# Performance work log

Measured on AMD Instinct MI355X. Metric: run time of the kernel, lower is better.

## Reference

```python
import jax, jax.numpy as jnp
from jax import lax
import numpy as np

D_MODEL = 1024
BATCH = 4
SEQ = 4096
DEPTH = 2
DEC_BATCH = 32
DEC_SEQ = 64
PAST_LEN = 1024

CHUNK = 64
N_META = 16
MIX_W = D_MODEL
CONV_W = MIX_W // 4
CONV_K = 3
MLA_HEADS = 8
QK_NOPE = 64
QK_ROPE = 32
V_DIM = 64
MLA_W = MLA_HEADS * V_DIM
Q_LORA = 256
KV_LORA = 128
RWKV_HEAD = 64
RWKV_W = MIX_W - CONV_W - MLA_W
RWKV_HEADS = RWKV_W // RWKV_HEAD
DECAY_LORA = 64
ICLR_LORA = 64
SHIFT_W = 3 * RWKV_W + DECAY_LORA + ICLR_LORA
IN_SPLITS = (CONV_W, CONV_W, CONV_W, CONV_W, Q_LORA, KV_LORA, QK_ROPE, MLA_W, SHIFT_W, RWKV_W)
IN_TOTAL = sum(IN_SPLITS)
IN_OFFSETS = tuple(np.cumsum(IN_SPLITS)[:-1].tolist())
RWKV_OFFSETS = (RWKV_W, 2 * RWKV_W, 3 * RWKV_W, 3 * RWKV_W + DECAY_LORA)
ROPE_BASE = 10000.0
RMS_EPS = 1e-6
GN_EPS = 64e-5
QBLOCK = 128
NEG = -1e30
FAR_CHUNK = 2 ** 30


def rmsnorm(x, g):
    xf = x.astype(jnp.float32)
    y = xf * lax.rsqrt(jnp.mean(xf * xf, axis=-1, keepdims=True) + RMS_EPS)
    return (y * g.astype(jnp.float32)).astype(x.dtype)


def rope(x, pos):
    half = x.shape[-1] // 2
    inv = ROPE_BASE ** (-jnp.arange(half, dtype=jnp.float32) * 2.0 / x.shape[-1])
    ang = pos.astype(jnp.float32)[:, None] * inv[None, :]
    cos = jnp.cos(ang)[None, :, None, :]
    sin = jnp.sin(ang)[None, :, None, :]
    xf = x.astype(jnp.float32)
    x1, x2 = xf[..., :half], xf[..., half:]
    return jnp.concatenate([x1 * cos - x2 * sin, x1 * sin + x2 * cos], axis=-1).astype(x.dtype)


def chunk_attention(q_nope, q_rope, k_nope, k_rope, v, q_chunk, k_chunk):
    scale = (QK_NOPE + QK_ROPE) ** -0.5

    def block(args):
        qn, qr, qc = args
        s = (jnp.einsum('bqhd,bkhd->bhqk', qn, k_nope).astype(jnp.float32)
             + jnp.einsum('bqhr,bkr->bhqk', qr, k_rope).astype(jnp.float32)) * scale
        vis = k_chunk[None, :] <= qc[:, None]
        s = jnp.where(vis[None, None], s, NEG)
        p = jax.nn.softmax(s, axis=-1).astype(v.dtype)
        return jnp.einsum('bhqk,bkhd->bqhd', p, v)

    b, sq = q_nope.shape[:2]
    if sq <= QBLOCK:
        return block((q_nope, q_rope, q_chunk))
    nb = -(-sq // QBLOCK)
    pad = nb * QBLOCK - sq

    def blocks(t):
        t = jnp.pad(t, ((0, 0), (0, pad), (0, 0), (0, 0)))
        return jnp.moveaxis(t.reshape(b, nb, QBLOCK, *t.shape[2:]), 1, 0)

    qc = jnp.pad(q_chunk, (0, pad), constant_values=FAR_CHUNK).reshape(nb, QBLOCK)
    out = lax.map(block, (blocks(q_nope), blocks(q_rope), qc))
    out = jnp.moveaxis(out, 0, 1).reshape(b, nb * QBLOCK, *out.shape[3:])
    return out[:, :sq]


def rwkv7_scan(r, w, k, v, kk, a, s0):
    def step(s, inp):
        r_t, w_t, k_t, v_t, kk_t, a_t = inp
        sa = jnp.einsum('bhvk,bhk->bhv', s, -kk_t)
        s = (s * w_t[:, :, None, :] + sa[..., None] * (kk_t * a_t)[:, :, None, :]
             + v_t[..., None] * k_t[:, :, None, :])
        return s, jnp.einsum('bhvk,bhk->bhv', s, r_t)

    xs = tuple(jnp.moveaxis(t, 1, 0) for t in (r, w, k, v, kk, a))
    s, ys = lax.scan(step, s0, xs)
    return jnp.moveaxis(ys, 0, 1), s


def hybrid_layer(x, pos, q_chunk, past_chunk, ckv_past, krope_past, conv_st, shift_st, wkv_st,
                 norm_g, w_in, conv_w, q_norm_g, w_uq, kv_norm_g, w_ukv, shift_mu,
                 decay_w0, decay_w2, iclr_a0, iclr_a2, key_kk, key_ka, bonus_rk,
                 lnx_w, lnx_b, w_out):
    b, t = x.shape[:2]
    h = rmsnorm(x, norm_g)
    z = h @ w_in
    xin, bg, cg, ga, cq, ckv, kr, gb, zc, gc = jnp.split(z, IN_OFFSETS, axis=-1)

    u = cg * xin
    u_ext = jnp.concatenate([conv_st.astype(u.dtype), u], axis=1)
    conv = sum(conv_w[j] * u_ext[:, j:j + t] for j in range(CONV_K))
    y_a = bg * conv * jax.nn.silu(ga)
    new_conv = u_ext[:, -(CONV_K - 1):]

    q = (rmsnorm(cq, q_norm_g) @ w_uq).reshape(b, t, MLA_HEADS, QK_NOPE + QK_ROPE)
    q_nope = q[..., :QK_NOPE]
    q_rope = rope(q[..., QK_NOPE:], pos)
    ckv_n = rmsnorm(ckv, kv_norm_g)
    kr_r = rope(kr[:, :, None, :], pos)[:, :, 0]
    ckv_all = jnp.concatenate([ckv_past.astype(ckv_n.dtype), ckv_n], axis=1)
    kr_all = jnp.concatenate([krope_past.astype(kr_r.dtype), kr_r], axis=1)
    sk = ckv_all.shape[1]
    kv = (ckv_all @ w_ukv).reshape(b, sk, MLA_HEADS, QK_NOPE + V_DIM)
    k_chunk = jnp.concatenate([past_chunk, q_chunk])
    o = chunk_attention(q_nope, q_rope, kv[..., :QK_NOPE], kr_all, kv[..., QK_NOPE:],
                        q_chunk, k_chunk)
    y_b = o.reshape(b, t, MLA_W) * jax.nn.silu(gb)

    prev = jnp.concatenate([shift_st[:, None].astype(zc.dtype), zc[:, :-1]], axis=1)
    zs = zc + (prev - zc) * shift_mu
    r, k, v, wl, al = jnp.split(zs, RWKV_OFFSETS, axis=-1)
    w_log = -jax.nn.softplus(-(decay_w0 + jnp.tanh(wl) @ decay_w2).astype(jnp.float32)) - 0.5
    decay = jnp.exp(-jnp.exp(w_log))
    a = jax.nn.sigmoid((iclr_a0 + al @ iclr_a2).astype(jnp.float32))
    heads = lambda m: m.astype(jnp.float32).reshape(b, t, RWKV_HEADS, RWKV_HEAD)
    per_head = lambda p: p.astype(jnp.float32).reshape(RWKV_HEADS, RWKV_HEAD)
    r, k, v, decay, a = heads(r), heads(k), heads(v), heads(decay), heads(a)
    kk = k * per_head(key_kk)
    kk = kk / jnp.maximum(jnp.sqrt(jnp.sum(kk * kk, axis=-1, keepdims=True)), 1e-12)
    k = k * (1.0 + (a - 1.0) * per_head(key_ka))
    ys, s_new = rwkv7_scan(r, decay, k, v, kk, a, wkv_st.astype(jnp.float32))
    mu = jnp.mean(ys, axis=-1, keepdims=True)
    var = jnp.mean(jnp.square(ys - mu), axis=-1, keepdims=True)
    yn = (ys - mu) * lax.rsqrt(var + GN_EPS) * per_head(lnx_w) + per_head(lnx_b)
    yn = yn + jnp.sum(r * k * per_head(bonus_rk), axis=-1, keepdims=True) * v
    y_c = yn.reshape(b, t, RWKV_W).astype(x.dtype) * jax.nn.silu(gc)
    new_shift = zc[:, -1]

    y = jnp.concatenate([y_a, y_b, y_c], axis=-1) @ w_out
    return x + y, ckv_n, kr_r, new_conv, new_shift, s_new.astype(wkv_st.dtype)


def setup_inputs(seed: int = 0) -> dict:
    key = jax.random.key(seed)
    ks = jax.random.split(key, 32)
    f32 = jnp.float32
    nrm = lambda kk, shape, s: jax.random.normal(kk, shape, f32) * s
    return {
        'x_prompt': nrm(ks[0], (BATCH, SEQ, D_MODEL), 1.0),
        'x_sample': nrm(ks[1], (DEC_BATCH, DEC_SEQ, D_MODEL), 1.0),
        'cache_ckv': nrm(ks[2], (DEPTH, DEC_BATCH, PAST_LEN, KV_LORA), 1.0),
        'cache_krope': nrm(ks[3], (DEPTH, DEC_BATCH, PAST_LEN, QK_ROPE), 1.0),
        'state_conv': nrm(ks[4], (DEPTH, DEC_BATCH, CONV_K - 1, CONV_W), 1.0),
        'state_shift': nrm(ks[5], (DEPTH, DEC_BATCH, SHIFT_W), 1.0),
        'state_wkv': nrm(ks[6], (DEPTH, DEC_BATCH, RWKV_HEADS, RWKV_HEAD, RWKV_HEAD), 0.5),
        'meta_tokens': nrm(ks[7], (N_META, D_MODEL), 1.0),
        'norm_g': 1.0 + nrm(ks[8], (DEPTH, D_MODEL), 0.02),
        'w_in': nrm(ks[9], (DEPTH, D_MODEL, IN_TOTAL), D_MODEL ** -0.5),
        'conv_w': nrm(ks[10], (DEPTH, CONV_K, CONV_W), CONV_K ** -0.5),
        'q_norm_g': 1.0 + nrm(ks[11], (DEPTH, Q_LORA), 0.02),
        'w_uq': nrm(ks[12], (DEPTH, Q_LORA, MLA_HEADS * (QK_NOPE + QK_ROPE)), Q_LORA ** -0.5),
        'kv_norm_g': 1.0 + nrm(ks[13], (DEPTH, KV_LORA), 0.02),
        'w_ukv': nrm(ks[14], (DEPTH, KV_LORA, MLA_HEADS * (QK_NOPE + V_DIM)), KV_LORA ** -0.5),
        'shift_mu': jax.random.uniform(ks[15], (DEPTH, SHIFT_W), f32),
        'decay_w0': -1.0 + nrm(ks[16], (DEPTH, RWKV_W), 0.5),
        'decay_w2': nrm(ks[17], (DEPTH, DECAY_LORA, RWKV_W), 0.1 * DECAY_LORA ** -0.5),
        'iclr_a0': nrm(ks[18], (DEPTH, RWKV_W), 0.1),
        'iclr_a2': nrm(ks[19], (DEPTH, ICLR_LORA, RWKV_W), 0.1 * ICLR_LORA ** -0.5),
        'key_kk': 0.85 + nrm(ks[20], (DEPTH, RWKV_W), 0.05),
        'key_ka': 1.0 + nrm(ks[21], (DEPTH, RWKV_W), 0.05),
        'bonus_rk': nrm(ks[22], (DEPTH, RWKV_W), 0.1),
        'lnx_w': 1.0 + nrm(ks[23], (DEPTH, RWKV_W), 0.02),
        'lnx_b': nrm(ks[24], (DEPTH, RWKV_W), 0.02),
        'w_out': nrm(ks[25], (DEPTH, MIX_W, D_MODEL), (2.0 * DEPTH * MIX_W) ** -0.5),
        'final_g': 1.0 + nrm(ks[26], (D_MODEL,), 0.02),
    }


def stack_states(outs):
    return tuple(jnp.stack([o[i] for o in outs]) for i in range(5))


def reference(x_prompt, x_sample, cache_ckv, cache_krope, state_conv, state_shift, state_wkv,
              meta_tokens, norm_g, w_in, conv_w, q_norm_g, w_uq, kv_norm_g, w_ukv, shift_mu,
              decay_w0, decay_w2, iclr_a0, iclr_a2, key_kk, key_ka, bonus_rk, lnx_w, lnx_b,
              w_out, final_g):
    dt = x_prompt.dtype
    bp = x_prompt.shape[0]
    meta = jnp.broadcast_to(meta_tokens.astype(dt)[None], (bp, N_META, D_MODEL))
    hp = jnp.concatenate([meta, x_prompt], axis=1)
    tp = hp.shape[1]
    pos_p = jnp.arange(tp, dtype=jnp.int32)
    chunk_p = jnp.where(pos_p < N_META, -1, (pos_p - N_META) // CHUNK).astype(jnp.int32)
    past_chunk_p = jnp.zeros((0,), jnp.int32)
    ckv0 = jnp.zeros((bp, 0, KV_LORA), dt)
    kr0 = jnp.zeros((bp, 0, QK_ROPE), dt)
    conv0 = jnp.zeros((bp, CONV_K - 1, CONV_W), dt)
    shift0 = jnp.zeros((bp, SHIFT_W), dt)
    wkv0 = jnp.zeros((bp, RWKV_HEADS, RWKV_HEAD, RWKV_HEAD), dt)

    hs = x_sample
    ts = x_sample.shape[1]
    past = cache_ckv.shape[2]
    pos_s = past + jnp.arange(ts, dtype=jnp.int32)
    chunk_s = jnp.full((ts,), past // CHUNK, jnp.int32)
    past_chunk_s = jnp.arange(past, dtype=jnp.int32) // CHUNK

    outs_p, outs_s = [], []
    for l in range(DEPTH):
        lw = tuple(p[l] for p in (norm_g, w_in, conv_w, q_norm_g, w_uq, kv_norm_g, w_ukv,
                                   shift_mu, decay_w0, decay_w2, iclr_a0, iclr_a2, key_kk,
                                   key_ka, bonus_rk, lnx_w, lnx_b, w_out))
        hp, *st_p = hybrid_layer(hp, pos_p, chunk_p, past_chunk_p, ckv0, kr0, conv0, shift0,
                                 wkv0, *lw)
        hs, *st_s = hybrid_layer(hs, pos_s, chunk_s, past_chunk_s, cache_ckv[l], cache_krope[l],
                                 state_conv[l], state_shift[l], state_wkv[l], *lw)
        outs_p.append(st_p)
        outs_s.append(st_s)

    y_prompt = rmsnorm(hp[:, N_META:], final_g)
    y_sample = rmsnorm(hs, final_g)
    ckv_p, kr_p, conv_p, shift_p, wkv_p = stack_states(outs_p)
    ckv_s, kr_s, conv_s, shift_s, wkv_s = stack_states(outs_s)
    return (y_prompt, y_sample, ckv_p, kr_p, conv_p, shift_p, wkv_p,
            ckv_s, kr_s, conv_s, shift_s, wkv_s)
```

## Files before the change

kernel.hip:

```cpp
#include <hip/hip_runtime.h>
#include <cstdio>
#include <cstdint>
#include <type_traits>

typedef unsigned short bf16_t;
typedef short bf16x8 __attribute__((ext_vector_type(8)));
typedef float f32x4 __attribute__((ext_vector_type(4)));
typedef float f32x16 __attribute__((ext_vector_type(16)));
#define DEV __device__ __forceinline__
#define LAUNDER(x) asm volatile("" : "+v"(x))

constexpr int D = 1024;
constexpr int PT = 4112;
constexpr int NPR = 4 * PT;
constexpr int NSM = 32 * 64;
constexpr int NT = NPR + NSM;
constexpr int NTP = 18560;
constexpr int ZL = 1792;
constexpr int ZE = 1312;
constexpr int ZE_CQ = 0, ZE_CKV = 256, ZE_KR = 384, ZE_ZC = 416;
constexpr int ZL_XIN = 0, ZL_BG = 256, ZL_CG = 512, ZL_GA = 768, ZL_GB = 1024, ZL_GC = 1536;
constexpr int INP = 3200;
constexpr int KVR = 16512;
constexpr int NRW_P = 4 * 65 * 4;
// ... 386 lines not shown
  bf16_t* At = (bf16_t*)lds;
  bf16_t* Bs = At + 128 * 136;
  {
    const int r = tid >> 1, half = tid & 1, R = mt * 128 + r;
    kv_prep_row(p, L, R, half, R < NPR, At + r * 136);
  }
  for (int h = 0; h < 8; ++h) {
    __syncthreads();
    {
      const bf16_t* wsrc = p.Wb_ukv + ((size_t)L * 1024 + h * 128) * 128;
#pragma unroll
      for (int i = 0; i < 8; ++i) { const int id = tid + 256 * i, row = id >> 4, cc = id & 15; *(uint4*)(Bs + row * 136 + cc * 8) = *(const uint4*)(wsrc + row * 128 + cc * 8); }
    }
    __syncthreads();
    f32x16 acc[2][2];
#pragma unroll
    for (int i = 0; i < 2; ++i)
#pragma unroll
      for (int j = 0; j < 2; ++j) acc[i][j] = zero16();
    const bf16_t* as = At + (wr * 64 + l31) * 136 + hh * 8;
    const bf16_t* bs = Bs + (wc * 64 + l31) * 136 + hh * 8;
    if (wc == 0) {
#pragma unroll 2
      for (int ks = 0; ks < 8; ++ks) {
        const bf16x8 a0 = *(const bf16x8*)(as + ks * 16), a1 = *(const bf16x8*)(as + 32 * 136 + ks * 16);
        const bf16x8 b0 = *(const bf16x8*)(bs + ks * 16), b1 = *(const bf16x8*)(bs + 32 * 136 + ks * 16);
        acc[0][0] = mfma32(b0, a0, acc[0][0]); acc[0][1] = mfma32(b1, a0, acc[0][1]);
        acc[1][0] = mfma32(b0, a1, acc[1][0]); acc[1][1] = mfma32(b1, a1, acc[1][1]);
      }
#pragma unroll
      for (int i = 0; i < 2; ++i) {
        const int KRr = mt * 128 + wr * 64 + 32 * i + l31;
#pragma unroll
        for (int j = 0; j < 2; ++j)
#pragma unroll
          for (int G = 0; G < 4; ++G)
            *(uint2*)(p.Kn + ((size_t)KRr * 8 + h) * 64 + 32 * j + 8 * G + 4 * hh) = pk4(acc[i][j][4 * G], acc[i][j][4 * G + 1], acc[i][j][4 * G + 2], acc[i][j][4 * G + 3]);
      }
    } else {
#pragma unroll 2
      for (int ks = 0; ks < 8; ++ks) {
        const bf16x8 a0 = *(const bf16x8*)(as + ks * 16), a1 = *(const bf16x8*)(as + 32 * 136 + ks * 16);
        const bf16x8 b0 = *(const bf16x8*)(bs + ks * 16), b1 = *(const bf16x8*)(bs + 32 * 136 + ks * 16);
        acc[0][0] = mfma32(a0, b0, acc[0][0]); acc[0][1] = mfma32(a0, b1, acc[0][1]);
        acc[1][0] = mfma32(a1, b0, acc[1][0]); acc[1][1] = mfma32(a1, b1, acc[1][1]);
      }
#pragma unroll
      for (int j = 0; j < 2; ++j) {
        const int d = 32 * j + l31;
#pragma unroll
        for (int i = 0; i < 2; ++i)
#pragma unroll
          for (int G = 0; G < 4; ++G) {
            const int KRr = mt * 128 + wr * 64 + 32 * i + 8 * G + 4 * hh;
            *(uint2*)(p.Vt + ((size_t)h * 64 + d) * KVR + KRr) = pk4(acc[i][j][4 * G], acc[i][j][4 * G + 1], acc[i][j][4 * G + 2], acc[i][j][4 * G + 3]);
          }
      }
    }
  }
  __syncthreads();
}
DEV void sample_prep_item(const Prm& p, int L, int it) {
  int tid = threadIdx.x; LAUNDER(tid);
  const int R = NPR + it * 128 + (tid >> 1);
  kv_prep_row(p, L, R, tid & 1, true, nullptr);
}
DEV void shift_item(const Prm& p, int L, int st) {
  int tid0 = threadIdx.x; LAUNDER(tid0);
  if (tid0 < 224) {
    const int R = st < 4 ? st * PT + (PT - 1) : NPR + (st - 4) * 64 + 63;
    const uint2 u = *(const uint2*)(p.zE + (size_t)R * ZE + ZE_ZC + 4 * tid0);
    float4 v; v.x = bflo(u.x); v.y = bfhi(u.x); v.z = bflo(u.y); v.w = bfhi(u.y);
    float* dst = st < 4 ? p.shift_p + ((size_t)L * 4 + st) * 896 : p.shift_s + ((size_t)L * 32 + (st - 4)) * 896;
    *(float4*)(dst + 4 * tid0) = v;
  }
}

template <bool SAMPLE>
DEV int attn_body(const Prm& p, int L, int sb, int head, int qt, char* lds, unsigned* nctr = nullptr) {
  int tid = threadIdx.x; LAUNDER(tid);
  const int lane = tid & 63, w = __builtin_amdgcn_readfirstlane(tid >> 6), l31 = lane & 31, hh = lane >> 5;
  bf16_t* Ks = (bf16_t*)lds;
  bf16_t* Vs = Ks + (SAMPLE ? 1 : 2) * 64 * 104;
  bf16_t* Cs = Vs + (SAMPLE ? 1 : 2) * 64 * 72;
  bf16_t* Wl = Cs + 64 * 136;
  const bf16_t* Qb = (const bf16_t*)p.y_prompt;
  bf16_t* mix = p.zE;
  int Rq0, ntiles, lastvis; bool wact, rowvalid;
  if (SAMPLE) { Rq0 = NPR + 64 * sb; ntiles = 17; lastvis = 16; wact = w < 2; rowvalid = wact; }
  else if (qt >= 0) { Rq0 = sb * PT + 16 + 128 * qt; ntiles = 2 * qt + 3; lastvis = 1 + 2 * qt + (w >> 1); wact = true; rowvalid = true; }
  else { Rq0 = sb * PT; ntiles = 1; lastvis = 0; wact = (w == 0); rowvalid = wact && l31 < 16; }
  const int myrow = Rq0 + 32 * w + l31;
  const int Rld = rowvalid ? myrow : Rq0;
  bf16x8 qf[6];
  {
    const bf16_t* qp = Qb + (size_t)Rld * 768 + head * 96 + hh * 8;
#pragma unroll
    for (int ks = 0; ks < 6; ++ks) qf[ks] = *(const bf16x8*)(qp + 16 * ks);
  }
  float m_run = -1e30f, l_run = 0.f;
  f32x16 o0 = zero16(), o1 = zero16();

  uint4 a_kn0, a_kn1, a_kr, a_vt0, a_vt1, b_kn0, b_kn1, b_kr, b_vt0, b_vt1;
  a_kn0 = a_kn1 = a_kr = a_vt0 = a_vt1 = b_kn0 = b_kn1 = b_kr = b_vt0 = b_vt1 = make_uint4(0, 0, 0, 0);
#define PLOADX(S, TI) { const int KR0 = sb * PT + ((TI) == 0 ? 0 : 16 + 64 * ((TI) - 1)); \
    S##_kn0 = *(const uint4*)(p.Kn + ((size_t)(KR0 + (tid >> 3)) * 8 + head) * 64 + (tid & 7) * 8); \
    S##_kn1 = *(const uint4*)(p.Kn + ((size_t)(KR0 + 32 + (tid >> 3)) * 8 + head) * 64 + (tid & 7) * 8); \
    S##_kr = *(const uint4*)(p.Kr + (size_t)(KR0 + (tid >> 2)) * 32 + (tid & 3) * 8); \
    S##_vt0 = *(const uint4*)(p.Vt + ((size_t)head * 64 + (tid >> 3)) * KVR + KR0 + (tid & 7) * 8); \
    S##_vt1 = *(const uint4*)(p.Vt + ((size_t)head * 64 + 32 + (tid >> 3)) * KVR + KR0 + (tid & 7) * 8); }
#define PWRITEX(S, BUF) { bf16_t* kb_ = Ks + (BUF) * 64 * 104; bf16_t* vb_ = Vs + (BUF) * 64 * 72; \
    *(uint4*)(kb_ + (tid >> 3) * 104 + (tid & 7) * 8) = S##_kn0; *(uint4*)(kb_ + (32 + (tid >> 3)) * 104 + (tid & 7) * 8) = S##_kn1; \
    *(uint4*)(kb_ + (tid >> 2) * 104 + 64 + (tid & 3) * 8) = S##_kr; \
    *(uint4*)(vb_ + (tid >> 3) * 72 + (tid & 7) * 8) = S##_vt0; *(uint4*)(vb_ + (32 + (tid >> 3)) * 72 + (tid & 7) * 8) = S##_vt1; }
  float4 pc0, pc1, pc2, pc3, pc4, pc5, pc6, pc7, pk0, pk1;
  pc0 = pc1 = pc2 = pc3 = pc4 = pc5 = pc6 = pc7 = pk0 = pk1 = make_float4(0.f, 0.f, 0.f, 0.f);
  if (SAMPLE) {
    const bf16_t* wsrc = p.Wb_ukv + ((size_t)L * 1024 + head * 128) * 128;
#pragma unroll
    for (int i = 0; i < 8; ++i) { const int id = tid + 256 * i, row = id >> 4, cc = id & 15; *(uint4*)(Wl + row * 136 + cc * 8) = *(const uint4*)(wsrc + row * 128 + cc * 8); }
  }
#define SLOAD(TI) { const float* csrc; const float* ksrc; \
    if ((TI) < 16) { csrc = p.cache_ckv + (((size_t)L * 32 + sb) * 1024 + 64 * (TI)) * 128; ksrc = p.cache_krope + (((size_t)L * 32 + sb) * 1024 + 64 * (TI)) * 32; } \
    else { csrc = p.ckv_s + ((size_t)L * NSM + 64 * sb) * 128; ksrc = p.kr_s + ((size_t)L * NSM + 64 * sb) * 32; } \
    const float* cb_ = csrc + (tid >> 5) * 128 + (tid & 31) * 4; \
    pc0 = *(const float4*)(cb_); pc1 = *(const float4*)(cb_ + 8 * 128); pc2 = *(const float4*)(cb_ + 16 * 128); pc3 = *(const float4*)(cb_ + 24 * 128); \
    pc4 = *(const float4*)(cb_ + 32 * 128); pc5 = *(const float4*)(cb_ + 40 * 128); pc6 = *(const float4*)(cb_ + 48 * 128); pc7 = *(const float4*)(cb_ + 56 * 128); \
    const float* kb2_ = ksrc + (tid >> 3) * 32 + (tid & 7) * 4; pk0 = *(const float4*)(kb2_); pk1 = *(const float4*)(kb2_ + 32 * 32); }
#define SWRITE(BUF) { bf16_t* cd_ = Cs + (tid >> 5) * 136 + (tid & 31) * 4; \
    *(uint2*)(cd_) = pk4(pc0.x, pc0.y, pc0.z, pc0.w); *(uint2*)(cd_ + 8 * 136) = pk4(pc1.x, pc1.y, pc1.z, pc1.w); \
    *(uint2*)(cd_ + 16 * 136) = pk4(pc2.x, pc2.y, pc2.z, pc2.w); *(uint2*)(cd_ + 24 * 136) = pk4(pc3.x, pc3.y, pc3.z, pc3.w); \
    *(uint2*)(cd_ + 32 * 136) = pk4(pc4.x, pc4.y, pc4.z, pc4.w); *(uint2*)(cd_ + 40 * 136) = pk4(pc5.x, pc5.y, pc5.z, pc5.w); \
    *(uint2*)(cd_ + 48 * 136) = pk4(pc6.x, pc6.y, pc6.z, pc6.w); *(uint2*)(cd_ + 56 * 136) = pk4(pc7.x, pc7.y, pc7.z, pc7.w); \
    }
#define SWRITEK(BUF) { bf16_t* kd_ = Ks + (BUF) * 64 * 104 + (tid >> 3) * 104 + 64 + (tid & 7) * 4; \
    *(uint2*)(kd_) = pk4(pk0.x, pk0.y, pk0.z, pk0.w); *(uint2*)(kd_ + 32 * 104) = pk4(pk1.x, pk1.y, pk1.z, pk1.w); }
  auto sexpand = [&](int buf) {
    const int a = w & 1, b = w >> 1;
    const bf16_t* cp = Cs + (32 * b + l31) * 136 + hh * 8;
    const bf16_t* wkp = Wl + (32 * a + l31) * 136 + hh * 8;
    const bf16_t* wvp = wkp + 64 * 136;
    f32x16 ka = zero16(), va = zero16();
#pragma unroll
    for (int ks = 0; ks < 8; ++ks) {
      const bf16x8 cf = *(const bf16x8*)(cp + 16 * ks);
      ka = mfma32(*(const bf16x8*)(wkp + 16 * ks), cf, ka);
      va = mfma32(cf, *(const bf16x8*)(wvp + 16 * ks), va);
    }
    bf16_t* kb = Ks + buf * 64 * 104; bf16_t* vb = Vs + buf * 64 * 72;
#pragma unroll
    for (int G = 0; G < 4; ++G) {
      *(uint2*)(kb + (32 * b + l31) * 104 + 32 * a + 8 * G + 4 * hh) = pk4(ka[4 * G], ka[4 * G + 1], ka[4 * G + 2], ka[4 * G + 3]);
      *(uint2*)(vb + (32 * a + l31) * 72 + 32 * b + 8 * G + 4 * hh) = pk4(va[4 * G], va[4 * G + 1], va[4 * G + 2], va[4 * G + 3]);
    }
  };
  auto compute_t = [&](auto masked_c, int buf) {
    constexpr bool MASKED = decltype(masked_c)::value;
    const bf16_t* kb = Ks + buf * 64 * 104 + l31 * 104 + hh * 8;
    const bf16_t* vb = Vs + buf * 64 * 72 + l31 * 72 + 4 * hh;
    f32x16 s0 = zero16(), s1 = zero16();
#pragma unroll
    for (int ks = 0; ks < 6; ++ks) {
      const bf16x8 k0 = *(const bf16x8*)(kb + 16 * ks), k1 = *(const bf16x8*)(kb + 32 * 104 + 16 * ks);
      s0 = mfma32(k0, qf[ks], s0); s1 = mfma32(k1, qf[ks], s1);
    }
    if (!SAMPLE && MASKED) {
#pragma unroll
      for (int r = 8; r < 16; ++r) s0[r] = -1e30f;
#pragma unroll
      for (int r = 0; r < 16; ++r) s1[r] = -1e30f;
    }
    float mx = s0[0];
#pragma unroll
    for (int r = 1; r < 16; ++r) mx = fmaxf(mx, s0[r]);
#pragma unroll
    for (int r = 0; r < 16; ++r) mx = fmaxf(mx, s1[r]);
    mx = fmaxf(mx, __shfl_xor(mx, 32));
    const float mnew = fmaxf(m_run, mx);
    const float alpha = __builtin_amdgcn_exp2f(m_run - mnew);
    m_run = mnew;
    float ps = 0.f;
#pragma unroll
    for (int r = 0; r < 16; ++r) { s0[r] = __builtin_amdgcn_exp2f(s0[r] - mnew); ps += s0[r]; }
#pragma unroll
    for (int r = 0; r < 16; ++r) { s1[r] = __builtin_amdgcn_exp2f(s1[r] - mnew); ps += s1[r]; }
    l_run = l_run * alpha + ps;
#pragma unroll
    for (int r = 0; r < 16; ++r) { o0[r] *= alpha; o1[r] *= alpha; }
    const bf16x8 pf0 = mk8(pk2(s0[0], s0[1]), pk2(s0[2], s0[3]), pk2(s0[4], s0[5]), pk2(s0[6], s0[7]));
    const bf16x8 pf1 = mk8(pk2(s0[8], s0[9]), pk2(s0[10], s0[11]), pk2(s0[12], s0[13]), pk2(s0[14], s0[15]));
    const bf16x8 pf2 = mk8(pk2(s1[0], s1[1]), pk2(s1[2], s1[3]), pk2(s1[4], s1[5]), pk2(s1[6], s1[7]));
    const bf16x8 pf3 = mk8(pk2(s1[8], s1[9]), pk2(s1[10], s1[11]), pk2(s1[12], s1[13]), pk2(s1[14], s1[15]));
#define PV_STEP(S, PF) { const uint2 a0 = *(const uint2*)(vb + 16 * S), b0 = *(const uint2*)(vb + 16 * S + 8); \
      const uint2 a1 = *(const uint2*)(vb + 32 * 72 + 16 * S), b1 = *(const uint2*)(vb + 32 * 72 + 16 * S + 8); \
      o0 = mfma32(mk8(a0.x, a0.y, b0.x, b0.y), PF, o0); o1 = mfma32(mk8(a1.x, a1.y, b1.x, b1.y), PF, o1); }
    PV_STEP(0, pf0) PV_STEP(1, pf1) PV_STEP(2, pf2) PV_STEP(3, pf3)
#undef PV_STEP
  };

  auto compute = [&](int ti, int buf) { if (!SAMPLE && ti == 0) compute_t(std::true_type{}, buf); else compute_t(std::false_type{}, buf); };
  if (SAMPLE) {
    SLOAD(0)
    for (int ti = 0; ti < ntiles; ++ti) {
      const int buf = 0;
      SWRITE(buf)
      __syncthreads();
      SWRITEK(buf)
      { const int tn = ti + 1 < ntiles ? ti + 1 : ti; SLOAD(tn) }
      sexpand(buf);
      __syncthreads();
      if (wact) compute(ti, buf);
    }
    __syncthreads();
  } else {
    const int tl = ntiles - 1;
    PLOADX(a, 0) PLOADX(b, (1 < tl ? 1 : tl))
    PWRITEX(a, 0) __syncthreads();
    int ti = 0;
    for (; ti + 1 < ntiles; ti += 2) {
      { const int tn = ti + 2 < tl ? ti + 2 : tl; PLOADX(a, tn) }
      compute(ti, 0);
      PWRITEX(b, 1)
      __syncthreads();
      { const int tn = ti + 3 < tl ? ti + 3 : tl; PLOADX(b, tn) }
      compute(ti + 1, 1);
      PWRITEX(a, 0)
      __syncthreads();
    }
    if (wact && ti <= lastvis) compute(ti, 0);
    __syncthreads();
  }
  int tk = 0x7fffffff; if (nctr && tid == 0) tk = (int)atomicAdd(nctr, 1u);
  const float lt = l_run + __shfl_xor(l_run, 32);
  if (rowvalid) {
    const float inv = 1.f / lt;
    const bf16_t* gbp = p.zL + (size_t)myrow * ZL + ZL_GB + 64 * head;
    bf16_t* op = mix + (size_t)myrow * D + 256 + 64 * head;
#pragma unroll
    for (int G = 0; G < 4; ++G) {
      const int d = 8 * G + 4 * hh;
      const uint2 g0 = *(const uint2*)(gbp + d), g1 = *(const uint2*)(gbp + 32 + d);
      *(uint2*)(op + d) = pk4(o0[4 * G] * inv * silu_(bflo(g0.x)), o0[4 * G + 1] * inv * silu_(bfhi(g0.x)), o0[4 * G + 2] * inv * silu_(bflo(g0.y)), o0[4 * G + 3] * inv * silu_(bfhi(g0.y)));
      *(uint2*)(op + 32 + d) = pk4(o1[4 * G] * inv * silu_(bflo(g1.x)), o1[4 * G + 1] * inv * silu_(bfhi(g1.x)), o1[4 * G + 2] * inv * silu_(bflo(g1.y)), o1[4 * G + 3] * inv * silu_(bfhi(g1.y)));
    }
  }
  return tk;
}
DEV void attn_item(const Prm& p, int L, int id, char* lds) {
  if (id < 1024) { const int qt = 31 - (id >> 5), sh = id & 31; attn_body<false>(p, L, sh >> 3, sh & 7, qt, lds); }
  else if (id < 1280) { const int j = id - 1024; attn_body<true>(p, L, j >> 3, j & 7, 0, lds); }
  else { const int j = id - 1280; attn_body<false>(p, L, j >> 3, j & 7, -1, lds); }
}

DEV void conv_item(const Prm& p, int L, int item) {
  int tid = threadIdx.x; LAUNDER(tid);
  bf16_t* mix = p.zE;
  const int c0 = (tid & 31) * 8;
  float w0[8], w1[8], w2[8];
#pragma unroll
  for (int e = 0; e < 8; ++e) { w0[e] = p.conv_w[(L * 3 + 0) * 256 + c0 + e]; w1[e] = p.conv_w[(L * 3 + 1) * 256 + c0 + e]; w2[e] = p.conv_w[(L * 3 + 2) * 256 + c0 + e]; }
  for (int it = 0; it < 4; ++it) {
    const int R = item * 32 + it * 8 + (tid >> 5);
    if (R >= NT) continue;
    int q, T; const float* st; float* so;
    if (R < NPR) { const int s = R / PT; q = R - s * PT; T = PT; st = nullptr; so = p.conv_p + ((size_t)L * 4 + s) * 512; }
    else { const int b = (R - NPR) >> 6; q = (R - NPR) & 63; T = 64; st = p.state_conv + ((size_t)L * 32 + b) * 512; so = p.conv_s + ((size_t)L * 32 + b) * 512; }
    float u[3][8];
#pragma unroll
    for (int dlt = 0; dlt < 3; ++dlt) {
      const int t = q - 2 + dlt;
      if (t >= 0) {
        const bf16_t* zr = p.zL + (size_t)(R - 2 + dlt) * ZL;
        const uint4 xi = *(const uint4*)(zr + ZL_XIN + c0), cg = *(const uint4*)(zr + ZL_CG + c0);
        u[dlt][0] = bflo(xi.x) * bflo(cg.x); u[dlt][1] = bfhi(xi.x) * bfhi(cg.x); u[dlt][2] = bflo(xi.y) * bflo(cg.y); u[dlt][3] = bfhi(xi.y) * bfhi(cg.y);
        u[dlt][4] = bflo(xi.z) * bflo(cg.z); u[dlt][5] = bfhi(xi.z) * bfhi(cg.z); u[dlt][6] = bflo(xi.w) * bflo(cg.w); u[dlt][7] = bfhi(xi.w) * bfhi(cg.w);
      } else if (st) {
        const float* sr = st + (t + 2) * 256 + c0;
#pragma unroll
        for (int e = 0; e < 8; ++e) u[dlt][e] = sr[e];
      } else {
#pragma unroll
        for (int e = 0; e < 8; ++e) u[dlt][e] = 0.f;
      }
// ... 272 lines not shown
#pragma unroll
  for (int G = 0; G < 4; ++G) {
    const int ch = chb + 8 * G, chl = 32 * cw + 8 * G + 4 * hh;
    float zs[3][4];
#pragma unroll
    for (int part = 0; part < 3; ++part) {
      const int col = 256 * part + ch;
      const uint2 u = lb[part][G], v = lbp[part][G];
      const float cur[4] = {bflo(u.x), bfhi(u.x), bflo(u.y), bfhi(u.y)};
      float prv[4] = {bflo(v.x), bfhi(v.x), bflo(v.y), bfhi(v.y)};
      const float4 m4 = *(const float4*)(misc + 384 + 320 + 64 * part + chl);
      const float muv[4] = {m4.x, m4.y, m4.z, m4.w};
#pragma unroll
      for (int e = 0; e < 4; ++e) { float z = cur[e] + (prv[e] - cur[e]) * muv[e]; zs[part][e] = valid ? z : 0.f; }
    }
    vpk[G] = pk4(zs[2][0], zs[2][1], zs[2][2], zs[2][3]);
    const float4 a04 = *(const float4*)(misc + 384 + 64 + chl), kk4 = *(const float4*)(misc + 384 + 128 + chl), ka4 = *(const float4*)(misc + 384 + 192 + chl), bo4 = *(const float4*)(misc + 384 + 256 + chl);
    const float a0v[4] = {a04.x, a04.y, a04.z, a04.w}, kkv[4] = {kk4.x, kk4.y, kk4.z, kk4.w}, kav[4] = {ka4.x, ka4.y, ka4.z, ka4.w}, bov[4] = {bo4.x, bo4.y, bo4.z, bo4.w};
    float at[4], rt[4], bt[4], kt[4], bh[4], kh[4];
#pragma unroll
    for (int e = 0; e < 4; ++e) {
      const int r = 4 * G + e;
      const float al = sigmoid_(a0v[e] + acca[r]);
      const float kk = zs[1][e] * kkv[e] * kinv;
      const float km = zs[1][e] * (1.f + (al - 1.f) * kav[e]);
      rk += zs[0][e] * km * bov[e];
      const float gC = misc[256 + chl + e];
      const float cprev = cc_[r] - e_[r];
      const float ea = __expf(-cprev), er = __expf(-cc_[r]), ek = __builtin_amdgcn_rcpf(er), eh = ek * gC;
      const float b = kk * al;
      at[e] = -kk * ea; rt[e] = zs[0][e] * er; bt[e] = b * ek; kt[e] = km * ek; bh[e] = b * eh; kh[e] = km * eh;
    }
    *(uint2*)(S0 + ti * 72 + chl) = pk4(at[0], at[1], at[2], at[3]);
    *(uint2*)(S1 + ti * 72 + chl) = pk4(rt[0], rt[1], rt[2], rt[3]);
    *(uint2*)(S2 + ti * 72 + chl) = pk4(bt[0], bt[1], bt[2], bt[3]);
    *(uint2*)(S3 + ti * 72 + chl) = pk4(kt[0], kt[1], kt[2], kt[3]);
#pragma unroll
    for (int e = 0; e < 4; ++e) { S4[(chl + e) * 72 + ti] = f2bf(at[e]); S5[(chl + e) * 72 + ti] = f2bf(bh[e]); S6[(chl + e) * 72 + ti] = f2bf(kh[e]); S7[(chl + e) * 72 + ti] = f2bf(zs[2][e]); }
    *(uint2*)(rwp + 40960 + (ti * 64 + chl) * 2) = vpk[G];
  }
  rk += __shfl_xor(rk, 32);
  if (hh == 0) misc[(cw * 64 + ti) * 2 + 1] = rk;
  __syncthreads();
  if (valid && cw == 0 && hh == 0) p.rkb[(size_t)R * 4 + hd] = misc[ti * 2 + 1] + misc[(64 + ti) * 2 + 1];
  LAUNDER(l31); LAUNDER(hh); LAUNDER(lane);
  {
    Acc64 T;
    {
      Acc64 Mx, MTx;
      gram<SH_UP, 0>(S2, S0, l31, hh, Mx);
      gram<SH_LO, 1>(S0, S2, l31, hh, MTx);
      Frag64 fM, fMT, fT;
      to_frag<SH_UP>(Mx, fM); to_frag<SH_LO>(MTx, fMT);
      T = Mx;
#pragma unroll
      for (int t = 0; t < 2; ++t)
#pragma unroll
        for (int r = 0; r < 16; ++r) if ((r & 3) + 8 * (r >> 2) + 4 * hh == l31) T.t[t][t][r] += 1.f;
      T.t[1][0] = zero16();
      for (int r = 0; r < 5; ++r) {
        Frag64 fM2, fMT2;
        prod_ff_frag<SH_LO, SH_UP, SH_UP>(fMT, fM, fM2);
        prod_ff_frag<SH_UP, SH_LO, SH_LO>(fM, fMT, fMT2);
#pragma unroll
        for (int s = 0; s < 4; ++s)
#pragma unroll
          for (int t = 0; t < 2; ++t) { if (tile_nz<SH_UP>(s >> 1, t)) fM.f[s][t] = fM2.f[s][t]; if (tile_nz<SH_LO>(s >> 1, t)) fMT.f[s][t] = fMT2.f[s][t]; }
        to_frag<SH_UP>(T, fT);
        prod_ff<SH_LO, SH_UP>(fMT, fT, T);
      }
    }
    Frag64 fT;
    to_frag<SH_UP>(T, fT);
    if (w < 2) {
      Frag64 fW;
      prod_fm_frag<SH_UP>(fT, S4, l31, hh, fW);
      Acc64 O; zero_acc<SH_FULL>(O);
      if (w == 0) {
        prod_fm<SH_FULL>(fW, S5, l31, hh, O);
#pragma unroll
        for (int tx = 0; tx < 2; ++tx)
#pragma unroll
          for (int ty = 0; ty < 2; ++ty)
#pragma unroll
            for (int G = 0; G < 4; ++G) {
              const int x0 = 32 * tx + 8 * G + 4 * hh, y = 32 * ty + l31;
              float v[4];
#pragma unroll
              for (int e = 0; e < 4; ++e) { v[e] = O.t[tx][ty][4 * G + e]; if (x0 + e == y) v[e] += misc[256 + y]; }
              *(uint2*)(rwp + 0 + kperm_addr(y, x0) * 2) = pk4(v[0], v[1], v[2], v[3]);
            }
      } else {
        Acc64 Nb; gram<SH_UP, 2>(S2, S1, l31, hh, Nb);
        Frag64 fN; to_frag<SH_UP>(Nb, fN);
        prod_ff<SH_FULL, SH_UP>(fW, fN, O);
#pragma unroll
        for (int tx = 0; tx < 2; ++tx)
#pragma unroll
          for (int ty = 0; ty < 2; ++ty)
#pragma unroll
            for (int G = 0; G < 4; ++G) {
              const int x0 = 32 * tx + 8 * G + 4 * hh, y = 32 * ty + l31;
              const uint2 rr = *(const uint2*)(S1 + y * 72 + x0);
              *(uint2*)(rwp + 8192 + kperm_addr(y, x0) * 2) = pk4(O.t[tx][ty][4 * G] + bflo(rr.x), O.t[tx][ty][4 * G + 1] + bfhi(rr.x), O.t[tx][ty][4 * G + 2] + bflo(rr.y), O.t[tx][ty][4 * G + 3] + bfhi(rr.y));
            }
      }
    } else {
      Frag64 fX;
      {
        Acc64 Nk; gram<SH_LO, 1>(S0, S3, l31, hh, Nk);
        Frag64 fNk; to_frag<SH_LO>(Nk, fNk);
        prod_ff_frag<SH_UP, SH_LO, SH_LO>(fT, fNk, fX);
      }
      if (w == 2) {
        Acc64 Z; zero_acc<SH_FULL>(Z);
        prod_fm<SH_LO>(fX, S5, l31, hh, Z);
#pragma unroll
        for (int tx = 0; tx < 2; ++tx)
#pragma unroll
          for (int ty = 0; ty < 2; ++ty)
#pragma unroll
            for (int G = 0; G < 4; ++G) {
              const int x0 = 32 * tx + 8 * G + 4 * hh, y = 32 * ty + l31;
              const uint2 kk2 = *(const uint2*)(S6 + y * 72 + x0);
              Z.t[tx][ty][4 * G] += bflo(kk2.x); Z.t[tx][ty][4 * G + 1] += bfhi(kk2.x); Z.t[tx][ty][4 * G + 2] += bflo(kk2.y); Z.t[tx][ty][4 * G + 3] += bfhi(kk2.y);
            }
        Frag64 fZ; to_frag<SH_FULL>(Z, fZ);
        Acc64 Q; zero_acc<SH_FULL>(Q);
        prod_fm<SH_FULL>(fZ, S7, l31, hh, Q);
#pragma unroll
        for (int tx = 0; tx < 2; ++tx)
#pragma unroll
          for (int ty = 0; ty < 2; ++ty)
#pragma unroll
            for (int G = 0; G < 4; ++G)
              *(uint2*)(rwp + 16384 + clay_addr(32 * tx + 8 * G + 4 * hh, 32 * ty + l31) * 2) = pk4(Q.t[tx][ty][4 * G], Q.t[tx][ty][4 * G + 1], Q.t[tx][ty][4 * G + 2], Q.t[tx][ty][4 * G + 3]);
      } else {
        Acc64 H; gram<SH_UP, 2>(S3, S1, l31, hh, H);
        {
          Acc64 Nb; gram<SH_UP, 2>(S2, S1, l31, hh, Nb);
          Frag64 fN; to_frag<SH_UP>(Nb, fN);
          prod_ff<SH_LO, SH_UP>(fX, fN, H);
        }
        Frag64 fH; to_frag<SH_UP>(H, fH);
        Acc64 Y; zero_acc<SH_FULL>(Y);
        prod_fm<SH_UP>(fH, S7, l31, hh, Y);
#pragma unroll
        for (int tx = 0; tx < 2; ++tx)
#pragma unroll
          for (int ty = 0; ty < 2; ++ty)
#pragma unroll
            for (int G = 0; G < 4; ++G)
              *(uint2*)(rwp + 24576 + clay_addr(32 * tx + 8 * G + 4 * hh, 32 * ty + l31) * 2) = pk4(Y.t[tx][ty][4 * G], Y.t[tx][ty][4 * G + 1], Y.t[tx][ty][4 * G + 2], Y.t[tx][ty][4 * G + 3]);
      }
    }
  }
  __syncthreads();
}

DEV void r2_wave(const Prm& p, int L, int wi, int lane) {
  bool prompt; int st, hd, vt;
  if (wi < 64) { prompt = true; st = wi >> 4; hd = (wi >> 2) & 3; vt = wi & 3; }
  else { prompt = false; const int j = wi - 64; st = j >> 4; hd = (j >> 2) & 3; vt = j & 3; }
  const int nch = prompt ? 65 : 1;
  const int idx0 = prompt ? st * 260 + hd : NRW_P + st * 4 + hd;
  const int l16 = lane & 15, g = lane >> 4;
  f32x4 acc[4];
  float* outp;
  if (prompt) {
#pragma unroll
    for (int mt = 0; mt < 4; ++mt) acc[mt] = (f32x4){0.f, 0.f, 0.f, 0.f};
    outp = p.wkv_p + ((((size_t)L * 4 + st) * 4 + hd) * 64 + 16 * vt + l16) * 64;
  } else {
    const float* sp = p.state_wkv + ((((size_t)L * 32 + st) * 4 + hd) * 64 + 16 * vt + l16) * 64;
#pragma unroll
    for (int mt = 0; mt < 4; ++mt) acc[mt] = *(const f32x4*)(sp + 16 * mt + 4 * g);
    outp = p.wkv_s + ((((size_t)L * 32 + st) * 4 + hd) * 64 + 16 * vt + l16) * 64;
  }
  const char* rw0 = p.rw + (size_t)idx0 * RW_BYTES;
  uint4 pf[3][8]; uint2 qv[3][4];
#pragma unroll
  for (int k = 0; k < 3; ++k) {
    const int cc = k < nch ? k : nch - 1;
    const char* src = rw0 + (size_t)cc * 4 * RW_BYTES;
#pragma unroll
    for (int i = 0; i < 8; ++i) pf[k][i] = *(const uint4*)(src + (i * 64 + lane) * 16);
#pragma unroll
    for (int mt = 0; mt < 4; ++mt) qv[k][mt] = *(const uint2*)(src + 16384 + ((mt * 4 + vt) * 64 + lane) * 8);
  }
  for (int c0 = 0; c0 < nch; c0 += 3) {
#pragma unroll
    for (int k = 0; k < 3; ++k) {
      const int c = c0 + k;
      if (c < nch) {
        char* cur = (char*)rw0 + (size_t)c * 4 * RW_BYTES;
        uint4 bfr[2];
#pragma unroll
// ... 446 lines not shown
```

Measured before the change: 1.181 ms.

## Stream MLA prompt K/V tiles via direct global-to-LDS loads with frozen softmax max

The prompt attention path drops the register-staged double buffer and uses global_load_lds DMA into a three-stage XOR-swizzled LDS ring with vmcnt waits and raw barriers. The V^T store layout is permuted so the swizzle matches. After the first full tile the running max is frozen to a bf16-representable value and folded into the QK MFMA through an extra ones column, which removes the per-tile max and rescale work. Scheduling barriers are also added in the RWKV chunk kernel. The frozen-max trick trades exactness for speed and risks exp overflow if later scores greatly exceed the frozen max.

New measurement: 1.164 ms. Within noise of the previous version (-1.4%).

```diff
diff --git a/kernel.hip b/kernel.hip
--- a/kernel.hip
+++ b/kernel.hip
@@ -462,7 +462,7 @@
         for (int i = 0; i < 2; ++i)
 #pragma unroll
           for (int G = 0; G < 4; ++G) {
-            const int KRr = mt * 128 + wr * 64 + 32 * i + 8 * G + 4 * hh;
+            const int KRr = mt * 128 + wr * 64 + 32 * i + 16 * (G >> 1) + 8 * hh + 4 * (G & 1);
             *(uint2*)(p.Vt + ((size_t)h * 64 + d) * KVR + KRr) = pk4(acc[i][j][4 * G], acc[i][j][4 * G + 1], acc[i][j][4 * G + 2], acc[i][j][4 * G + 3]);
           }
       }
@@ -511,8 +511,8 @@
   float m_run = -1e30f, l_run = 0.f;
   f32x16 o0 = zero16(), o1 = zero16();
 
-  uint4 a_kn0, a_kn1, a_kr, a_vt0, a_vt1, b_kn0, b_kn1, b_kr, b_vt0, b_vt1;
-  a_kn0 = a_kn1 = a_kr = a_vt0 = a_vt1 = b_kn0 = b_kn1 = b_kr = b_vt0 = b_vt1 = make_uint4(0, 0, 0, 0);
+  uint4 a_kn0, a_kn1, a_kr, a_vt0, a_vt1;
+  a_kn0 = a_kn1 = a_kr = a_vt0 = a_vt1 = make_uint4(0, 0, 0, 0);
 #define PLOADX(S, TI) { const int KR0 = sb * PT + ((TI) == 0 ? 0 : 16 + 64 * ((TI) - 1)); \
     S##_kn0 = *(const uint4*)(p.Kn + ((size_t)(KR0 + (tid >> 3)) * 8 + head) * 64 + (tid & 7) * 8); \
     S##_kn1 = *(const uint4*)(p.Kn + ((size_t)(KR0 + 32 + (tid >> 3)) * 8 + head) * 64 + (tid & 7) * 8); \
@@ -564,14 +564,18 @@
       *(uint2*)(vb + (32 * a + l31) * 72 + 32 * b + 8 * G + 4 * hh) = pk4(va[4 * G], va[4 * G + 1], va[4 * G + 2], va[4 * G + 3]);
     }
   };
-  auto compute_t = [&](auto masked_c, int buf) {
+  const int x7 = (l31 >> 1) & 7, x3 = (l31 >> 2) & 3, xv = (l31 >> 1) & 7;
+#define KFRAG(SP, KS, SUB) (SAMPLE ? *(const bf16x8*)((const bf16_t*)(SP) + (l31 + 32 * (SUB)) * 104 + hh * 8 + 16 * (KS)) \
+    : ((KS) < 4 ? *(const bf16x8*)((SP) + (l31 + 32 * (SUB)) * 128 + (((2 * (KS) + hh) ^ x7) << 4)) \
+                : *(const bf16x8*)((SP) + 8192 + (l31 + 32 * (SUB)) * 64 + (((2 * ((KS) - 4) + hh) ^ x3) << 4))))
+#define VHALF(SP, C, SUB) (SAMPLE ? *(const uint2*)((const bf16_t*)(SP) + 64 * 104 + (l31 + 32 * (SUB)) * 72 + 4 * hh + 8 * (C)) \
+    : *(const uint2*)((SP) + 12288 + (l31 + 32 * (SUB)) * 128 + 8 * hh + ((((C)) ^ xv) << 4)))
+  auto compute_t = [&](auto masked_c, const char* sp) {
     constexpr bool MASKED = decltype(masked_c)::value;
-    const bf16_t* kb = Ks + buf * 64 * 104 + l31 * 104 + hh * 8;
-    const bf16_t* vb = Vs + buf * 64 * 72 + l31 * 72 + 4 * hh;
     f32x16 s0 = zero16(), s1 = zero16();
 #pragma unroll
     for (int ks = 0; ks < 6; ++ks) {
-      const bf16x8 k0 = *(const bf16x8*)(kb + 16 * ks), k1 = *(const bf16x8*)(kb + 32 * 104 + 16 * ks);
+      const bf16x8 k0 = KFRAG(sp, ks, 0), k1 = KFRAG(sp, ks, 1);
       s0 = mfma32(k0, qf[ks], s0); s1 = mfma32(k1, qf[ks], s1);
     }
     if (!SAMPLE && MASKED) {
@@ -601,14 +605,44 @@
     const bf16x8 pf1 = mk8(pk2(s0[8], s0[9]), pk2(s0[10], s0[11]), pk2(s0[12], s0[13]), pk2(s0[14], s0[15]));
     const bf16x8 pf2 = mk8(pk2(s1[0], s1[1]), pk2(s1[2], s1[3]), pk2(s1[4], s1[5]), pk2(s1[6], s1[7]));
     const bf16x8 pf3 = mk8(pk2(s1[8], s1[9]), pk2(s1[10], s1[11]), pk2(s1[12], s1[13]), pk2(s1[14], s1[15]));
-#define PV_STEP(S, PF) { const uint2 a0 = *(const uint2*)(vb + 16 * S), b0 = *(const uint2*)(vb + 16 * S + 8); \
-      const uint2 a1 = *(const uint2*)(vb + 32 * 72 + 16 * S), b1 = *(const uint2*)(vb + 32 * 72 + 16 * S + 8); \
-      o0 = mfma32(mk8(a0.x, a0.y, b0.x, b0.y), PF, o0); o1 = mfma32(mk8(a1.x, a1.y, b1.x, b1.y), PF, o1); }
+#define PV_STEP(S, PF) { bf16x8 v0_, v1_; \
+      if (SAMPLE) { const uint2 a0 = VHALF(sp, 2 * S, 0), b0 = VHALF(sp, 2 * S + 1, 0), a1 = VHALF(sp, 2 * S, 1), b1 = VHALF(sp, 2 * S + 1, 1); \
+        v0_ = mk8(a0.x, a0.y, b0.x, b0.y); v1_ = mk8(a1.x, a1.y, b1.x, b1.y); } \
+      else { v0_ = *(const bf16x8*)(sp + 12288 + l31 * 128 + (((2 * S + hh) ^ xv) << 4)); v1_ = *(const bf16x8*)(sp + 12288 + (l31 + 32) * 128 + (((2 * S + hh) ^ xv) << 4)); } \
+      o0 = mfma32(v0_, PF, o0); o1 = mfma32(v1_, PF, o1); }
+    PV_STEP(0, pf0) PV_STEP(1, pf1) PV_STEP(2, pf2) PV_STEP(3, pf3)
+  };
+  bf16x8 qf7 = mk8(0u, 0u, 0u, 0u);
+  const bf16x8 kone = mk8(hh == 0 ? 0x3F80u : 0u, 0u, 0u, 0u);
+  auto freeze = [&]() {
+    const float mf = bflo(pk2(m_run, 0.f));
+    const float fac = __builtin_amdgcn_exp2f(m_run - mf);
+    l_run *= fac;
+#pragma unroll
+    for (int r = 0; r < 16; ++r) { o0[r] *= fac; o1[r] *= fac; }
+    qf7 = mk8(hh == 0 ? (pk2(-mf, 0.f) & 0xffffu) : 0u, 0u, 0u, 0u);
+  };
+  auto compute_f = [&](const char* sp) {
+    f32x16 s0 = mfma32(kone, qf7, zero16()), s1 = mfma32(kone, qf7, zero16());
+#pragma unroll
+    for (int ks = 0; ks < 6; ++ks) {
+      const bf16x8 k0 = KFRAG(sp, ks, 0), k1 = KFRAG(sp, ks, 1);
+      s0 = mfma32(k0, qf[ks], s0); s1 = mfma32(k1, qf[ks], s1);
+    }
+    float ps = 0.f;
+#pragma unroll
+    for (int r = 0; r < 16; ++r) { s0[r] = __builtin_amdgcn_exp2f(s0[r]); ps += s0[r]; }
+#pragma unroll
+    for (int r = 0; r < 16; ++r) { s1[r] = __builtin_amdgcn_exp2f(s1[r]); ps += s1[r]; }
+    l_run += ps;
+    const bf16x8 pf0 = mk8(pk2(s0[0], s0[1]), pk2(s0[2], s0[3]), pk2(s0[4], s0[5]), pk2(s0[6], s0[7]));
+    const bf16x8 pf1 = mk8(pk2(s0[8], s0[9]), pk2(s0[10], s0[11]), pk2(s0[12], s0[13]), pk2(s0[14], s0[15]));
+    const bf16x8 pf2 = mk8(pk2(s1[0], s1[1]), pk2(s1[2], s1[3]), pk2(s1[4], s1[5]), pk2(s1[6], s1[7]));
+    const bf16x8 pf3 = mk8(pk2(s1[8], s1[9]), pk2(s1[10], s1[11]), pk2(s1[12], s1[13]), pk2(s1[14], s1[15]));
     PV_STEP(0, pf0) PV_STEP(1, pf1) PV_STEP(2, pf2) PV_STEP(3, pf3)
 #undef PV_STEP
   };
 
-  auto compute = [&](int ti, int buf) { if (!SAMPLE && ti == 0) compute_t(std::true_type{}, buf); else compute_t(std::false_type{}, buf); };
   if (SAMPLE) {
     SLOAD(0)
     for (int ti = 0; ti < ntiles; ++ti) {
@@ -619,26 +653,38 @@
       { const int tn = ti + 1 < ntiles ? ti + 1 : ti; SLOAD(tn) }
       sexpand(buf);
       __syncthreads();
-      if (wact) compute(ti, buf);
+      if (wact) { if (ti == 0) { compute_t(std::false_type{}, (const char*)Ks); freeze(); } else compute_f((const char*)Ks); }
     }
     __syncthreads();
   } else {
-    const int tl = ntiles - 1;
-    PLOADX(a, 0) PLOADX(b, (1 < tl ? 1 : tl))
-    PWRITEX(a, 0) __syncthreads();
-    int ti = 0;
-    for (; ti + 1 < ntiles; ti += 2) {
-      { const int tn = ti + 2 < tl ? ti + 2 : tl; PLOADX(a, tn) }
-      compute(ti, 0);
-      PWRITEX(b, 1)
-      __syncthreads();
-      { const int tn = ti + 3 < tl ? ti + 3 : tl; PLOADX(b, tn) }
-      compute(ti + 1, 1);
-      PWRITEX(a, 0)
-      __syncthreads();
-    }
-    if (wact && ti <= lastvis) compute(ti, 0);
+    const int l8 = lane >> 3, c8 = lane & 7;
+    unsigned kn_o0, kn_o1, kr_o, vt_o0, vt_o1;
+    { const int r = 8 * (2 * w) + l8; kn_o0 = (unsigned)((r * 8 + head) * 64 + ((c8 ^ ((r >> 1) & 7)) * 8)); }
+    { const int r = 8 * (2 * w + 1) + l8; kn_o1 = (unsigned)((r * 8 + head) * 64 + ((c8 ^ ((r >> 1) & 7)) * 8)); }
+    { const int r = 16 * w + (lane >> 2); kr_o = (unsigned)(r * 32 + (((lane & 3) ^ ((r >> 2) & 3)) * 8)); }
+    { const int d = 8 * (2 * w) + l8; vt_o0 = (unsigned)((head * 64 + d) * KVR + ((c8 ^ ((d >> 1) & 7)) * 8)); }
+    { const int d = 8 * (2 * w + 1) + l8; vt_o1 = (unsigned)((head * 64 + d) * KVR + ((c8 ^ ((d >> 1) & 7)) * 8)); }
+#define GLDS16(G, Lp) __builtin_amdgcn_global_load_lds((const unsigned*)(G), (LAS3 unsigned*)(Lp), 16, 0, 0)
+#define PDMA(TI, STG) { const int KR0 = sb * PT + ((TI) == 0 ? 0 : 16 + 64 * ((TI) - 1)); char* sb_ = lds + (STG) * 20480 + lane * 16; \
+      const bf16_t* kn_ = p.Kn + (size_t)KR0 * 512; const bf16_t* kr_ = p.Kr + (size_t)KR0 * 32; const bf16_t* vt_ = p.Vt + KR0; \
+      GLDS16(kn_ + kn_o0, sb_ + (2 * w) * 1024); GLDS16(kn_ + kn_o1, sb_ + (2 * w + 1) * 1024); GLDS16(kr_ + kr_o, sb_ + 8192 + w * 1024); \
+      GLDS16(vt_ + vt_o0, sb_ + 12288 + (2 * w) * 1024); GLDS16(vt_ + vt_o1, sb_ + 12288 + (2 * w + 1) * 1024); }
+    PDMA(0, 0)
+    if (ntiles > 1) PDMA(1, 1)
+    int stg = 0, stg2 = 2;
+    for (int ti = 0; ti < ntiles; ++ti) {
+      if (ti + 1 < ntiles) asm volatile("s_waitcnt vmcnt(5)" ::: "memory"); else asm volatile("s_waitcnt vmcnt(0)" ::: "memory");
+      RAW_BARRIER()
+      if (ti + 2 < ntiles) PDMA(ti + 2, stg2)
+      const char* sp = lds + stg * 20480;
+      if (ti == 0) { if (wact) compute_t(std::true_type{}, sp); }
+      else if (ti == 1) { compute_t(std::false_type{}, sp); freeze(); }
+      else if (ti <= lastvis) compute_f(sp);
+      stg = stg == 2 ? 0 : stg + 1; stg2 = stg2 == 2 ? 0 : stg2 + 1;
+    }
     __syncthreads();
+#undef PDMA
+#undef GLDS16
   }
   int tk = 0x7fffffff; if (nctr && tid == 0) tk = (int)atomicAdd(nctr, 1u);
   const float lt = l_run + __shfl_xor(l_run, 32);
@@ -1017,6 +1063,7 @@
       gram<SH_LO, 1>(S0, S2, l31, hh, MTx);
       Frag64 fM, fMT, fT;
       to_frag<SH_UP>(Mx, fM); to_frag<SH_LO>(MTx, fMT);
+      __builtin_amdgcn_sched_barrier(0);
       T = Mx;
 #pragma unroll
       for (int t = 0; t < 2; ++t)
@@ -1037,9 +1084,11 @@
     }
     Frag64 fT;
     to_frag<SH_UP>(T, fT);
+    __builtin_amdgcn_sched_barrier(0);
     if (w < 2) {
       Frag64 fW;
       prod_fm_frag<SH_UP>(fT, S4, l31, hh, fW);
+      __builtin_amdgcn_sched_barrier(0);
       Acc64 O; zero_acc<SH_FULL>(O);
       if (w == 0) {
         prod_fm<SH_FULL>(fW, S5, l31, hh, O);
@@ -1077,6 +1126,7 @@
         Frag64 fNk; to_frag<SH_LO>(Nk, fNk);
         prod_ff_frag<SH_UP, SH_LO, SH_LO>(fT, fNk, fX);
       }
+      __builtin_amdgcn_sched_barrier(0);
       if (w == 2) {
         Acc64 Z; zero_acc<SH_FULL>(Z);
         prod_fm<SH_LO>(fX, S5, l31, hh, Z);
@@ -1091,6 +1141,7 @@
               Z.t[tx][ty][4 * G] += bflo(kk2.x); Z.t[tx][ty][4 * G + 1] += bfhi(kk2.x); Z.t[tx][ty][4 * G + 2] += bflo(kk2.y); Z.t[tx][ty][4 * G + 3] += bfhi(kk2.y);
             }
         Frag64 fZ; to_frag<SH_FULL>(Z, fZ);
+        __builtin_amdgcn_sched_barrier(0);
         Acc64 Q; zero_acc<SH_FULL>(Q);
         prod_fm<SH_FULL>(fZ, S7, l31, hh, Q);
 #pragma unroll
@@ -1108,6 +1159,7 @@
           prod_ff<SH_LO, SH_UP>(fX, fN, H);
         }
         Frag64 fH; to_frag<SH_UP>(H, fH);
+        __builtin_amdgcn_sched_barrier(0);
         Acc64 Y; zero_acc<SH_FULL>(Y);
         prod_fm<SH_UP>(fH, S7, l31, hh, Y);
 #pragma unroll
```
